# Kernel tuning notes

Hardware: AMD Instinct MI355X
Metric: run time of the kernel (lower is better)

The kernel has to match this reference:

```python
import math
import jax, jax.numpy as jnp
from jax import lax

D_MODEL = 2048
BATCH = 4
SEQ = 2048
DEPTH = 2
DEC_BATCH = 128
DEC_SEQ = 4
PAST_LEN = 16384

N_META = 16
CHUNK = 64
N_EVEN = (DEPTH + 1) // 2
N_ODD = DEPTH // 2

H_A = 8
DK_A = 128
DV_A = 128
H_B = 4
DK_B = 128
DV_B = 256
EVEN_SIZES = (H_A * DK_A, H_A * DK_A, H_A * DV_A, H_A * DV_A, H_B * DK_B, H_B * DK_B, H_B * DV_B, H_B * DV_B)
EVEN_IN = sum(EVEN_SIZES)
EVEN_MIX = H_A * DV_A + H_B * DV_B

H_C = 16
P_C = 64
N_C = 128
G_C = 2
CONV_W = 4
DI_C = H_C * P_C
CONV_DIM = DI_C + 2 * G_C * N_C
H_D = 16
P_D = 64
DI_D = H_D * P_D
R_W = 64
R_A = 64
R_G = 160
RWKV_SIZES = (DI_D, DI_D, DI_D, R_W, R_A, R_G)
SHIFT_DIM = sum(RWKV_SIZES)
ODD_SIZES = (DI_C, CONV_DIM, H_C, SHIFT_DIM)
ODD_IN = sum(ODD_SIZES)
ODD_MIX = DI_C + DI_D

PEER_KEYS = 128
PEER_EXPERTS = PEER_KEYS * PEER_KEYS
PEER_HEADS = 8
PEER_TOPK = 16
PEER_QDIM = 256
PEER_BLOCK = 128

ALPHA = (2.0 * DEPTH) ** 0.25
BETA = (8.0 * DEPTH) ** -0.25
LN_EPS = 1e-5
RMS_EPS = 1e-6
RWKV_GN_EPS = 64e-5
ROPE_BASE = 10000.0
F32 = jnp.float32


def split_cols(a, sizes):
    out, start = [], 0
    for s in sizes:
        out.append(a[..., start:start + s])
        start += s
    return out


def layer_norm(x, g=None, b=None, eps=LN_EPS):
    xf = x.astype(F32)
    mu = jnp.mean(xf, -1, keepdims=True)
    var = jnp.mean(jnp.square(xf - mu), -1, keepdims=True)
    y = (xf - mu) * lax.rsqrt(var + eps)
    if g is not None:
        y = y * g + b
    return y.astype(x.dtype)


def rms_norm(x, g, eps=RMS_EPS):
    xf = x.astype(F32)
    return (xf * lax.rsqrt(jnp.mean(xf * xf, -1, keepdims=True) + eps) * g).astype(x.dtype)


def to_heads(a, h):
    bn, t, _ = a.shape
    return a.reshape(bn, t, h, -1).transpose(0, 2, 1, 3)


def rotary(x, pos):
    half = x.shape[-1] // 2
    inv = ROPE_BASE ** (-jnp.arange(half, dtype=F32) / half)
    ang = pos.astype(F32)[:, None] * inv
    cos, sin = jnp.cos(ang)[:, None, :], jnp.sin(ang)[:, None, :]
    x1, x2 = x[..., :half], x[..., half:]
    return jnp.concatenate([x1 * cos - x2 * sin, x1 * sin + x2 * cos], -1).astype(x.dtype)


def scalar_decay_chunk(q, k, v, logf, s0):
    L = q.shape[2]
    causal = jnp.tril(jnp.ones((L, L), dtype=bool))
    b = jnp.cumsum(logf.astype(F32), axis=-1)
    seg = jnp.exp(jnp.where(causal, b[..., :, None] - b[..., None, :], -jnp.inf))
    scores = jnp.einsum('bhtk,bhsk->bhts', q, k) * seg
    o = jnp.einsum('bhts,bhsv->bhtv', scores, v) + jnp.einsum('bhtk,bhkv->bhtv', q * jnp.exp(b)[..., None], s0)
    b_end = b[..., -1:]
    s = jnp.exp(b_end)[..., None] * s0 + jnp.einsum('bhsk,bhsv->bhkv', k * jnp.exp(b_end - b)[..., None], v)
    return o, s


def vector_decay_chunk(q, k, v, logf, s0):
    L = q.shape[2]
    causal = jnp.tril(jnp.ones((L, L), dtype=bool))
    b = jnp.cumsum(logf.astype(F32), axis=2)
    diff = b[:, :, :, None, :] - b[:, :, None, :, :]
    seg = jnp.exp(jnp.where(causal[:, :, None], diff, -jnp.inf))
    scores = jnp.einsum('bhtk,bhtsk,bhsk->bhts', q, seg, k)
    o = jnp.einsum('bhts,bhsv->bhtv', scores, v) + jnp.einsum('bhtk,bhkv->bhtv', q * jnp.exp(b), s0)
    b_end = b[:, :, -1:, :]
    s = jnp.exp(b_end[:, :, 0, :])[..., None] * s0 + jnp.einsum('bhsk,bhsv->bhkv', k * jnp.exp(b_end - b), v)
    return o, s


def run_chunks(chunk_fn, q, k, v, logf, s0, lead):
    T = q.shape[2]
    s = s0.astype(F32)
    parts = []
    if lead > 0:
        o_head, s = chunk_fn(q[:, :, :lead], k[:, :, :lead], v[:, :, :lead], logf[:, :, :lead], s)
        parts.append(o_head)
    rest = T - lead
    if rest > 0:
        n = rest // CHUNK

        def split(a):
            a = a[:, :, lead:]
            a = a.reshape(a.shape[:2] + (n, CHUNK) + a.shape[3:])
            return jnp.moveaxis(a, 2, 0)

        def step(carry, xs):
            o_c, carry = chunk_fn(xs[0], xs[1], xs[2], xs[3], carry)
            return carry, o_c

        s, o_rest = lax.scan(step, s, (split(q), split(k), split(v), split(logf)))
        o_rest = jnp.moveaxis(o_rest, 0, 2)
        parts.append(o_rest.reshape(o_rest.shape[:2] + (rest,) + o_rest.shape[4:]))
    return jnp.concatenate(parts, axis=2), s


def rwkv7_scan(r, decay, k, v, kk, a, s0):
    def step(s, inp):
        r_t, w_t, k_t, v_t, kk_t, a_t = inp
        sa = jnp.einsum('bhij,bhj->bhi', s, -kk_t)
        s = s * w_t[:, :, None, :] + sa[..., None] * (kk_t * a_t)[:, :, None, :] + v_t[..., None] * k_t[:, :, None, :]
        return s, jnp.einsum('bhij,bhj->bhi', s, r_t)

    xs = tuple(jnp.moveaxis(t.astype(F32), 1, 0) for t in (r, decay, k, v, kk, a))
    s, ys = lax.scan(step, s0.astype(F32), xs)
    return jnp.moveaxis(ys, 0, 1), s


def even_mixer(x, pos, lead, s_hgrn, s_ret, lb, w_in, norm_g, w_out):
    bn, T, _ = x.shape
    aq, af, ai, ag, bq, bk, bv, bg = split_cols(x @ w_in, EVEN_SIZES)
    af32 = af.astype(F32)
    log_f = jnp.log(lb + (1.0 - lb) * jax.nn.sigmoid(af32))
    k_a = (1.0 - lb) * jax.nn.sigmoid(-af32)
    o_a, s_hgrn_new = run_chunks(vector_decay_chunk, to_heads(jax.nn.silu(aq), H_A), to_heads(k_a, H_A),
                                 to_heads(ai, H_A), to_heads(log_f, H_A), s_hgrn, lead)
    o_a = rms_norm(o_a.transpose(0, 2, 1, 3), norm_g).reshape(bn, T, -1) * jax.nn.silu(ag)
    qb = rotary(bq.reshape(bn, T, H_B, DK_B), pos)
    kb = rotary(bk.reshape(bn, T, H_B, DK_B), pos) * DK_B ** -0.5
    log_gamma = jnp.log(1.0 - 2.0 ** (-5.0 - jnp.arange(H_B, dtype=F32)))
    log_f_b = jnp.broadcast_to(log_gamma[None, :, None], (bn, H_B, T))
    o_b, s_ret_new = run_chunks(scalar_decay_chunk, qb.transpose(0, 2, 1, 3), kb.transpose(0, 2, 1, 3),
                                to_heads(bv, H_B), log_f_b, s_ret, lead)
    o_b = layer_norm(o_b.transpose(0, 2, 1, 3)).reshape(bn, T, -1) * jax.nn.silu(bg)
    y = jnp.concatenate([o_a, o_b], -1) @ w_out
    return y, s_hgrn_new.astype(s_hgrn.dtype), s_ret_new.astype(s_ret.dtype)


def odd_mixer(x, lead, s_ssm, s_conv, s_wkv, s_shift, w, i):
    bn, T, _ = x.shape
    z, xbc, dt_raw, rw = split_cols(x @ w['odd_w_in'][i], ODD_SIZES)
    xpad = jnp.concatenate([s_conv.astype(xbc.dtype), xbc], axis=1)
    new_conv = xpad[:, -(CONV_W - 1):]
    cw = w['conv_w'][i]
    conv = w['conv_b'][i] + xpad[:, 0:T] * cw[0]
    for j in range(1, CONV_W):
        conv = conv + xpad[:, j:j + T] * cw[j]
    xc, bm, cm = split_cols(jax.nn.silu(conv), (DI_C, G_C * N_C, G_C * N_C))
    dt = jax.nn.softplus(dt_raw.astype(F32) + w['dt_bias'][i])
    log_f = jnp.transpose(dt * -jnp.exp(w['a_log'][i].astype(F32)), (0, 2, 1))
    xh = xc.reshape(bn, T, H_C, P_C)
    rep = H_C // G_C
    bh = jnp.repeat(bm.reshape(bn, T, G_C, N_C), rep, axis=2)
    ch = jnp.repeat(cm.reshape(bn, T, G_C, N_C), rep, axis=2)
    o_c, s_ssm_new = run_chunks(scalar_decay_chunk, ch.transpose(0, 2, 1, 3), bh.transpose(0, 2, 1, 3),
                                (xh * dt[..., None]).transpose(0, 2, 1, 3), log_f, s_ssm, lead)
    y_c = o_c.transpose(0, 2, 1, 3) + xh * w['d_skip'][i][:, None]
    y_c = (y_c.reshape(bn, T, DI_C) * jax.nn.silu(z)).reshape(bn, T, G_C, DI_C // G_C)
    y_c = rms_norm(y_c, w['ssm_norm_g'][i].reshape(G_C, DI_C // G_C)).reshape(bn, T, DI_C)
    prev = jnp.concatenate([s_shift[:, None].astype(rw.dtype), rw[:, :-1]], axis=1)
    new_shift = rw[:, -1]
    rw = rw + (prev - rw) * w['shift_mu'][i]
    r, k, v, dw, da, dg = split_cols(rw, RWKV_SIZES)
    w_log = -jax.nn.softplus(-(w['rwkv_w0'][i] + jnp.tanh(dw) @ w['rwkv_w2'][i]).astype(F32)) - 0.5
    decay = jnp.exp(-jnp.exp(w_log))
    a = jax.nn.sigmoid(w['rwkv_a0'][i] + da @ w['rwkv_a2'][i])
    g = jax.nn.sigmoid(dg) @ w['rwkv_g2'][i]

    def hd(t):
        return t.reshape(bn, T, H_D, P_D)

    kk = hd(k * w['rwkv_k_k'][i]).astype(F32)
    kk = kk / jnp.maximum(jnp.linalg.norm(kk, axis=-1, keepdims=True), 1e-12)
    k = k * (1.0 + (a - 1.0) * w['rwkv_k_a'][i])
    y_d, s_wkv_new = rwkv7_scan(hd(r), hd(decay), hd(k), hd(v), kk, hd(a), s_wkv)
    y_d = layer_norm(y_d, w['lnx_g'][i].reshape(H_D, P_D), w['lnx_b'][i].reshape(H_D, P_D), RWKV_GN_EPS)
    y_d = y_d + jnp.sum(hd(r) * hd(k) * w['rwkv_r_k'][i], -1, keepdims=True) * hd(v)
    y_d = y_d.reshape(bn, T, DI_D) * g
    y = jnp.concatenate([y_c, y_d], -1) @ w['odd_w_out'][i]
    return (y, s_ssm_new.astype(s_ssm.dtype), new_conv.astype(s_conv.dtype),
            s_wkv_new.astype(s_wkv.dtype), new_shift.astype(s_shift.dtype))


def peer(x, w_query, sub_keys, u_tab, v_tab):
    bn, T, _ = x.shape
    xt = x.reshape(-1, D_MODEL)
    M = xt.shape[0]
    q = (xt @ w_query).reshape(M, PEER_HEADS, 2, PEER_QDIM // 2)
    s = jnp.einsum('mhcd,hcnd->mhcn', q, sub_keys).astype(F32)
# ... rest of the reference not shown
```

## Files before the change

kernel.hip:

```cpp
#include <hip/hip_runtime.h>
#include <hip/hip_bf16.h>
#include <hip/hip_cooperative_groups.h>
#include <cstdio>
#include <cmath>
namespace cg = cooperative_groups;

#define DEVI __device__ __forceinline__
typedef unsigned short u16;
using bf16x8 = __attribute__((ext_vector_type(8))) short;
using f32x4 = __attribute__((ext_vector_type(4))) float;
using u32x4 = __attribute__((ext_vector_type(4))) unsigned int;

constexpr int D = 2048;
constexpr int TP = 2064;
constexpr int MPR = 8256;
constexpr int M = 8768;
constexpr int MP = 8832;
constexpr int N0 = 7168;
constexpr int N1 = 6016;
constexpr float ALPHA = 1.41421356237f;

constexpr size_t SZ_TAB = (size_t)16384 * 2048 * 2;
constexpr size_t OFF_UB = 0;
constexpr size_t OFF_VB = OFF_UB + SZ_TAB;
constexpr size_t OFF_WIN0 = OFF_VB + SZ_TAB;
constexpr size_t OFF_WOUT0 = OFF_WIN0 + (size_t)N0 * 2048 * 2;
constexpr size_t OFF_WQ0 = OFF_WOUT0 + (size_t)2048 * 2048 * 2;
constexpr size_t OFF_KEY0 = OFF_WQ0 + (size_t)2048 * 2048 * 2;
constexpr size_t OFF_WIN1 = OFF_KEY0 + (size_t)16 * 128 * 128 * 2;
constexpr size_t OFF_WOUT1 = OFF_WIN1 + (size_t)N1 * 2048 * 2;
constexpr size_t OFF_WQ1 = OFF_WOUT1 + (size_t)2048 * 2048 * 2;
constexpr size_t OFF_KEY1 = OFF_WQ1 + (size_t)2048 * 2048 * 2;
constexpr size_t OFF_W2T = OFF_KEY1 + (size_t)16 * 128 * 128 * 2;
constexpr size_t OFF_A2T = OFF_W2T + (size_t)1024 * 64 * 2;
constexpr size_t OFF_G2T = OFF_A2T + (size_t)1024 * 64 * 2;
constexpr size_t OFF_LB = OFF_G2T + (size_t)1024 * 192 * 2;
constexpr size_t OFF_INVREV = OFF_LB + 1024 * 4;
constexpr size_t OFF_XF = OFF_INVREV + 64 * 8;
constexpr size_t OFF_XB = OFF_XF + (size_t)MP * 2048 * 4;
constexpr size_t OFF_PROJ = OFF_XB + (size_t)MP * 2048 * 2;
constexpr size_t OFF_GOUT = OFF_PROJ + (size_t)MP * N0 * 4;
constexpr size_t OFF_OMIX = OFF_GOUT + (size_t)MP * 2048 * 4;
constexpr size_t OFF_MIXB = OFF_OMIX + (size_t)MP * 2048 * 4;
constexpr size_t OFF_QB = OFF_MIXB + (size_t)MP * 2048 * 2;
constexpr size_t OFF_RKV = OFF_QB + (size_t)MP * 2048 * 2;
constexpr size_t OFF_DEC = OFF_RKV + (size_t)MP * 3072 * 4;
constexpr size_t OFF_AA = OFF_DEC + (size_t)MP * 1024 * 4;
constexpr size_t OFF_GG = OFF_AA + (size_t)MP * 1024 * 4;
constexpr size_t OFF_LRA = OFF_GG + (size_t)MP * 1024 * 4;
constexpr size_t OFF_LRB = OFF_LRA + (size_t)MP * 64 * 2;
constexpr size_t OFF_LRG = OFF_LRB + (size_t)MP * 64 * 2;
constexpr size_t OFF_DTA = OFF_LRG + (size_t)MP * 192 * 2;
constexpr size_t OFF_BON = OFF_DTA + (size_t)MP * 64 * 4;
constexpr size_t OFF_USC = OFF_BON + (size_t)MP * 16 * 4;
constexpr size_t OFF_VSC = OFF_USC + 16384 * 4;
constexpr size_t OFF_BAR = OFF_VSC + 16384 * 4;
constexpr size_t WS_TOTAL = OFF_BAR + 3456 * 4;
static_assert(WS_TOTAL <= (size_t)1 << 30, "workspace too large");

constexpr size_t O_YP = 0;
constexpr size_t O_YS = O_YP + (size_t)4 * 2048 * 2048;
constexpr size_t O_HGP = O_YS + (size_t)128 * 4 * 2048;
constexpr size_t O_HGS = O_HGP + (size_t)4 * 8 * 128 * 128;
constexpr size_t O_RTP = O_HGS + (size_t)128 * 8 * 128 * 128;
constexpr size_t O_RTS = O_RTP + (size_t)4 * 4 * 128 * 256;
constexpr size_t O_SSP = O_RTS + (size_t)128 * 4 * 128 * 256;
constexpr size_t O_SSS = O_SSP + (size_t)4 * 16 * 128 * 64;
constexpr size_t O_CVP = O_SSS + (size_t)128 * 16 * 128 * 64;
constexpr size_t O_CVS = O_CVP + (size_t)4 * 3 * 1536;
constexpr size_t O_WKP = O_CVS + (size_t)128 * 3 * 1536;
constexpr size_t O_WKS = O_WKP + (size_t)4 * 16 * 64 * 64;
constexpr size_t O_SHP = O_WKS + (size_t)128 * 16 * 64 * 64;
constexpr size_t O_SHS = O_SHP + (size_t)4 * 3360;

struct Params {
  const float* in[38];
  float* out;
  char* ws;
};
enum { I_XP = 0, I_XS, I_SHG, I_SRT, I_SSM, I_SCV, I_SWK, I_SSH, I_META, I_LNG, I_LNB, I_EWIN, I_LBL, I_HNG, I_EWOUT,
       I_OWIN, I_CVW, I_CVB, I_DTB, I_ALOG, I_DSK, I_SNG, I_MU, I_W0, I_W2, I_A0, I_A2, I_G2, I_KK, I_KA, I_RK,
       I_LXG, I_LXB, I_OWOUT, I_WQ, I_KEYS, I_PU, I_PV };

constexpr int SMEM_BYTES = 2 * 16 * 336 * 4 + 2 * 16 * 32 * 4;

DEVI u16 f2bf(float f) {
  unsigned u = __float_as_uint(f);
  u += 0x7fffu + ((u >> 16) & 1u);
  return (u16)(u >> 16);
}
DEVI unsigned pack2(float a, float b) { return (unsigned)f2bf(a) | ((unsigned)f2bf(b) << 16); }
DEVI float bflo(unsigned u) { return __uint_as_float(u << 16); }
DEVI float bfhi(unsigned u) { return __uint_as_float(u & 0xffff0000u); }
DEVI float sigmoidf_(float x) { return 1.0f / (1.0f + expf(-x)); }
DEVI float siluf_(float x) { return x / (1.0f + expf(-x)); }
DEVI float softplusf_(float x) { return fmaxf(x, 0.0f) + log1pf(expf(-fabsf(x))); }
DEVI float wsum(float v) {
#pragma unroll
  for (int o = 32; o > 0; o >>= 1) v += __shfl_xor(v, o, 64);
  return v;
}
DEVI float wmaxf_(float v) {
#pragma unroll
  for (int o = 32; o > 0; o >>= 1) v = fmaxf(v, __shfl_xor(v, o, 64));
  return v;
}
DEVI int wmini_(int v) {
#pragma unroll
  for (int o = 32; o > 0; o >>= 1) v = min(v, __shfl_xor(v, o, 64));
  return v;
}
template <int CTRL>
DEVI float dppf(float v) {
  return __int_as_float(__builtin_amdgcn_update_dpp(0, __float_as_int(v), CTRL, 0xF, 0xF, true));
}
DEVI float red8(float v) {
  v += dppf<0xB1>(v);
  v += dppf<0x4E>(v);
  v += dppf<0x141>(v);
  return v;
}
DEVI float red16(float v) {
  v = red8(v);
  v += dppf<0x140>(v);
  return v;
}
DEVI int row_pos(int row) { return row < MPR ? (row % TP) : (16384 + ((row - MPR) & 3)); }

DEVI void conv_bf16_flat(const float* __restrict__ src, u16* __restrict__ dst, size_t n4) {
  size_t stride = (size_t)gridDim.x * blockDim.x;
  for (size_t i = (size_t)blockIdx.x * blockDim.x + threadIdx.x; i < n4; i += stride) {
    float4 v = ((const float4*)src)[i];
    uint2 o;
    o.x = pack2(v.x, v.y);
    o.y = pack2(v.z, v.w);
    ((uint2*)dst)[i] = o;
  }
}

template <int MODE>
DEVI int colmap(int j) {
  if (MODE == 0) return j;
  if (MODE == 1) {
    if (j < 4096 || j >= 5120) return j;
    int hb = j & ~127, c = j & 127, span = c >> 6, p = c & 63;
    int d = (p < 32) ? (span * 32 + p) : (64 + span * 32 + (p - 32));
    return hb + d;
  }
  if (j < 2560) return j;
  if (j < 5920) return j + 16;
  if (j < 5936) return 2560 + (j - 5920);
  return -1;
}

template <int MODE>
DEVI void transpose_job(const float* __restrict__ src, int ldsrc, int Ksrc, u16* __restrict__ dst, int Kdst, int ndst,
                        float* smem) {
  int ktiles = Kdst / 64, ntiles = ndst / 64;
  int tid = threadIdx.x;
  for (int tile = blockIdx.x; tile < ktiles * ntiles; tile += gridDim.x) {
    int tn = tile / ktiles, tk = tile % ktiles;
    int j0 = tn * 64, k0 = tk * 64;
    int jj = tid & 63;
    int sc = colmap<MODE>(j0 + jj);
#pragma unroll
    for (int i = 0; i < 16; ++i) {
      int kk = i * 4 + (tid >> 6);
      float v = 0.f;
      if (sc >= 0 && (k0 + kk) < Ksrc) v = src[(size_t)(k0 + kk) * ldsrc + sc];
      smem[kk * 65 + jj] = v;
    }
    __syncthreads();
    int jr = tid >> 2, kq = (tid & 3) * 16;
    unsigned pk[8];
#pragma unroll
    for (int e = 0; e < 8; ++e) pk[e] = pack2(smem[(kq + 2 * e) * 65 + jr], smem[(kq + 2 * e + 1) * 65 + jr]);
    uint4* dp = (uint4*)(dst + (size_t)(j0 + jr) * Kdst + k0 + kq);
    dp[0] = make_uint4(pk[0], pk[1], pk[2], pk[3]);
    dp[1] = make_uint4(pk[4], pk[5], pk[6], pk[7]);
    __syncthreads();
  }
}

DEVI void phase0(const Params& p, float* smem) {
  char* ws = p.ws;
  conv_bf16_flat(p.in[I_KEYS], (u16*)(ws + OFF_KEY0), (size_t)16 * 128 * 128 / 4);
  conv_bf16_flat(p.in[I_KEYS] + (size_t)16 * 128 * 128, (u16*)(ws + OFF_KEY1), (size_t)16 * 128 * 128 / 4);
  transpose_job<1>(p.in[I_EWIN], N0, 2048, (u16*)(ws + OFF_WIN0), 2048, N0, smem);
  transpose_job<0>(p.in[I_EWOUT], 2048, 2048, (u16*)(ws + OFF_WOUT0), 2048, 2048, smem);
  transpose_job<0>(p.in[I_WQ], 2048, 2048, (u16*)(ws + OFF_WQ0), 2048, 2048, smem);
  transpose_job<0>(p.in[I_WQ] + (size_t)2048 * 2048, 2048, 2048, (u16*)(ws + OFF_WQ1), 2048, 2048, smem);
  transpose_job<2>(p.in[I_OWIN], 5936, 2048, (u16*)(ws + OFF_WIN1), 2048, N1, smem);
  transpose_job<0>(p.in[I_OWOUT], 2048, 2048, (u16*)(ws + OFF_WOUT1), 2048, 2048, smem);
  transpose_job<0>(p.in[I_W2], 1024, 64, (u16*)(ws + OFF_W2T), 64, 1024, smem);
  transpose_job<0>(p.in[I_A2], 1024, 64, (u16*)(ws + OFF_A2T), 64, 1024, smem);
  transpose_job<0>(p.in[I_G2], 1024, 160, (u16*)(ws + OFF_G2T), 192, 1024, smem);
  {
    float* XF = (float*)(ws + OFF_XF);
    u16* XB = (u16*)(ws + OFF_XB);
    size_t n4 = (size_t)MP * 512;
    size_t stride = (size_t)gridDim.x * blockDim.x;
    for (size_t i = (size_t)blockIdx.x * blockDim.x + threadIdx.x; i < n4; i += stride) {
      int row = (int)(i >> 9), c4 = (int)(i & 511);
      float4 v = make_float4(0.f, 0.f, 0.f, 0.f);
      if (row < MPR) {
        int b = row / TP, t = row % TP;
        const float* s = (t < 16) ? (p.in[I_META] + (size_t)t * D) : (p.in[I_XP] + ((size_t)b * 2048 + (t - 16)) * D);
        v = ((const float4*)s)[c4];
      } else if (row < M) {
        v = ((const float4*)(p.in[I_XS] + (size_t)(row - MPR) * D))[c4];
      }
      ((float4*)XF)[i] = v;
      uint2 o;
      o.x = pack2(v.x, v.y);
      o.y = pack2(v.z, v.w);
      ((uint2*)XB)[i] = o;
    }
  }
  if (blockIdx.x == 0) {
    float* LB = (float*)(ws + OFF_LB);
    const float* lg = p.in[I_LBL];
    for (int c = threadIdx.x; c < 1024; c += blockDim.x) {
      float a = lg[c], b = lg[1024 + c], d = lg[2048 + c];
      float m = fmaxf(a, fmaxf(b, d));
      float ea = expf(a - m), eb = expf(b - m), ed = expf(d - m);
      LB[c] = ea / (ea + eb + ed);
    }
    double* IR = (double*)(ws + OFF_INVREV);
    if (threadIdx.x < 64) {
      double d = (double)threadIdx.x;
      IR[threadIdx.x] = exp(-d * (9.210340371976184 / 64.0)) * 0.15915494309189535;
    }
  }
}

constexpr int G_LDS_STRIDE = 72;
template <class Epi>
DEVI void gemm_phase(const u16* __restrict__ A, int lda, int a_ntile_off, const u16* __restrict__ Bt, int K, int mtiles,
                     int ntiles, char* smem, Epi epi) {
  u16* SA = (u16*)smem;
  u16* SB = SA + 128 * G_LDS_STRIDE;
  const int tid = threadIdx.x, wid = tid >> 6, lane = tid & 63, wr = wid >> 1, wc = wid & 1, fr = lane & 15, fq = lane >> 4;
  const int ntot = mtiles * ntiles;
  const int nk = K / 64;
  for (int tile = blockIdx.x; tile < ntot; tile += gridDim.x) {
    int tm = tile / ntiles, tn = tile % ntiles;
    int brow = tm * 128, bcol = tn * 128;
    const u16* Ag = A + (size_t)brow * lda + (size_t)tn * a_ntile_off;
    const u16* Bg = Bt + (size_t)bcol * K;
    f32x4 acc[4][4];
#pragma unroll
    for (int m = 0; m < 4; ++m)
#pragma unroll
      for (int n = 0; n < 4; ++n) acc[m][n] = f32x4{0.f, 0.f, 0.f, 0.f};
    u32x4 ra[4], rb[4];
#pragma unroll
    for (int i = 0; i < 4; ++i) {
      int ch = tid + i * 256, r = ch >> 3, kc = ch & 7;
      ra[i] = *(const u32x4*)(Ag + (size_t)r * lda + kc * 8);
      rb[i] = *(const u32x4*)(Bg + (size_t)r * K + kc * 8);
    }
    for (int t = 0; t < nk; ++t) {
#pragma unroll
      for (int i = 0; i < 4; ++i) {
        int ch = tid + i * 256, r = ch >> 3, kc = ch & 7;
        *(u32x4*)(SA + r * G_LDS_STRIDE + kc * 8) = ra[i];
        *(u32x4*)(SB + r * G_LDS_STRIDE + kc * 8) = rb[i];
      }
      __syncthreads();
      if (t + 1 < nk) {
#pragma unroll
        for (int i = 0; i < 4; ++i) {
          int ch = tid + i * 256, r = ch >> 3, kc = ch & 7;
          ra[i] = *(const u32x4*)(Ag + (size_t)r * lda + (t + 1) * 64 + kc * 8);
          rb[i] = *(const u32x4*)(Bg + (size_t)r * K + (t + 1) * 64 + kc * 8);
        }
      }
#pragma unroll
      for (int kh = 0; kh < 2; ++kh) {
        bf16x8 At[4], Bl[4];
#pragma unroll
        for (int m = 0; m < 4; ++m)
          At[m] = *(const bf16x8*)(SA + (wr * 64 + m * 16 + fr) * G_LDS_STRIDE + kh * 32 + fq * 8);
#pragma unroll
        for (int n = 0; n < 4; ++n)
          Bl[n] = *(const bf16x8*)(SB + (wc * 64 + n * 16 + fr) * G_LDS_STRIDE + kh * 32 + fq * 8);
#pragma unroll
        for (int m = 0; m < 4; ++m)
#pragma unroll
          for (int n = 0; n < 4; ++n) acc[m][n] = __builtin_amdgcn_mfma_f32_16x16x32_bf16(At[m], Bl[n], acc[m][n], 0, 0, 0);
      }
      __syncthreads();
    }
#pragma unroll
    for (int m = 0; m < 4; ++m)
#pragma unroll
      for (int n = 0; n < 2; ++n)
#pragma unroll
        for (int j = 0; j < 4; ++j) {
          int row = brow + wr * 64 + m * 16 + fq * 4 + j;
          int col = bcol + wc * 64 + n * 16 + fr;
          epi(row, col, acc[m][n][j], acc[m][n + 2][j]);
        }
  }
}

struct Seg {
  int off;
  int ld;
  int n4;
};

template <int NS, int NF4, int RG>
DEVI void stage_init(const float* wsf, const Seg (&sg)[NS], int row0, int tid, const float* (&ptr)[RG], int (&ldv)[RG]) {
  asm volatile("" : "+v"(tid));
#pragma unroll
  for (int q = 0; q < RG; ++q) {
    int flat = tid + q * 256;
    int t = flat / NF4, f = flat % NF4;
    if (flat >= 16 * NF4) { t = 0; f = 0; }
    int off = 0, ld = 0, ff = f;
    bool done = false;
#pragma unroll
    for (int s = 0; s < NS; ++s) {
      bool here = (!done) && (ff < sg[s].n4);
      off = here ? (sg[s].off + (row0 + t) * sg[s].ld + ff * 4) : off;
      ld = here ? sg[s].ld : ld;
      ff = (done || here) ? ff : (ff - sg[s].n4);
      done = done || here;
    }
    ptr[q] = wsf + off;
    ldv[q] = ld;
  }
}
template <int NF4, int RG>
DEVI void stage_issue(const float* const (&ptr)[RG], const int (&ldv)[RG], int st, int nsteps, int tid, f32x4 (&rg)[RG]) {
#pragma unroll
  for (int q = 0; q < RG; ++q) {
    int flat = tid + q * 256;
    if (flat < nsteps * NF4) rg[q] = *(const f32x4*)(ptr[q] + (st * 16) * ldv[q]);
  }
}
template <int NF4, int RG>
DEVI void stage_commit(float* buf, int nsteps, int tid, const f32x4 (&rg)[RG]) {
#pragma unroll
  for (int q = 0; q < RG; ++q) {
    int flat = tid + q * 256;
    if (flat < nsteps * NF4) ((f32x4*)buf)[flat] = rg[q];
  }
}

template <int MODE>
DEVI void colrec_long(const float* wsf, const Seg (&sg)[4], int row0, int T, float gamma, float* outp, int ldo, float* stout, int st_ld,
                      float* smem) {
  constexpr int NF4 = 69, W = 276, RG = 5;
  const int tid = threadIdx.x, w = tid >> 6, lane = tid & 63, c = lane >> 4, s = lane & 15;
  float S[8];
#pragma unroll
  for (int i = 0; i < 8; ++i) S[i] = 0.f;
  float* buf0 = smem;
  float* buf1 = smem + 16 * 336;
  float* obuf = smem + 2 * 16 * 336;
  const int nst = (T + 15) / 16;
  f32x4 rg[RG];
  const float* sptr[RG];
  int sld[RG];
  stage_init<4, NF4, RG>(wsf, sg, row0, tid, sptr, sld);
  stage_issue<NF4, RG>(sptr, sld, 0, min(16, T), tid, rg);
  stage_commit<NF4, RG>(buf0, min(16, T), tid, rg);
  __syncthreads();
  auto step = [&](const float* sp, float* ob, int tt) {
    float4 a0 = *(const float4*)(sp + s * 8), a1 = *(const float4*)(sp + s * 8 + 4);
    float4 q0 = *(const float4*)(sp + 128 + s * 8), q1 = *(const float4*)(sp + 128 + s * 8 + 4);
    float a[8] = {a0.x, a0.y, a0.z, a0.w, a1.x, a1.y, a1.z, a1.w};
    float q[8] = {q0.x, q0.y, q0.z, q0.w, q1.x, q1.y, q1.z, q1.w};
    float val = sp[256 + w * 4 + c];
    float dA = gamma;
    if (MODE == 2) {
      val *= sp[272];
      dA = sp[273];
    }
    float o = 0.f;
#pragma unroll
    for (int i = 0; i < 8; ++i) {
      if (MODE == 0) S[i] = val + a[i] * (S[i] - val);
      else S[i] = dA * S[i] + a[i] * val;
      o += q[i] * S[i];
    }
    o = red16(o);
    if (s == 0) ob[tt * 16 + w * 4 + c] = o;
  };
#pragma unroll 1
  for (int st = 0; st < nst; ++st) {
    const int nthis = min(16, T - st * 16);
    const int nnext = min(16, T - (st + 1) * 16);
    if (st + 1 < nst) stage_issue<NF4, RG>(sptr, sld, st + 1, nnext, tid, rg);
    const float* b = (st & 1) ? buf1 : buf0;
    float* ob = obuf + (st & 1) * 512;
#pragma unroll 1
    for (int tt = 0; tt < nthis; tt += 4) {
      step(b + tt * W, ob, tt);
      step(b + (tt + 1) * W, ob, tt + 1);
      step(b + (tt + 2) * W, ob, tt + 2);
      step(b + (tt + 3) * W, ob, tt + 3);
    }
    if (st + 1 < nst) stage_commit<NF4, RG>((st & 1) ? buf0 : buf1, nnext, tid, rg);
    __syncthreads();
    if (tid < nthis * 4) {
      int t = tid >> 2, c4 = tid & 3;
      *(float4*)(outp + (size_t)(st * 16 + t) * ldo + c4 * 4) = *(const float4*)(ob + t * 16 + c4 * 4);
    }
  }
#pragma unroll
  for (int i = 0; i < 8; ++i) stout[(size_t)(s * 8 + i) * st_ld + w * 4 + c] = S[i];
  __syncthreads();
}

template <int MODE>
DEVI void colrec_short(const float* pa, int lda_, const float* pq, int ldq, const float* pc, int ldc, const float* pdt,
                       long row0, float gamma, const float* stin, float* stout, int st_ld, float* outp, int ldo,
                       float* smem) {
  const int tid = threadIdx.x, lane = tid & 63;
  const int wid = __builtin_amdgcn_readfirstlane(tid >> 6);
  const int k0 = wid * 32;
  float S[32];
#pragma unroll
  for (int i = 0; i < 32; ++i) S[i] = stin[(size_t)(k0 + i) * st_ld + lane];
#pragma unroll 1
  for (int t = 0; t < 4; ++t) {
    long row = row0 + t;
    float val = pc[(size_t)row * ldc + lane];
    float dA = gamma;
    if (MODE == 2) {
      val *= pdt[(size_t)row * 64];
      dA = pdt[(size_t)row * 64 + 1];
    }
    const float4* ap = (const float4*)(pa + (size_t)row * lda_ + k0);
    const float4* qp = (const float4*)(pq + (size_t)row * ldq + k0);
    float o = 0.f;
#pragma unroll
    for (int i4 = 0; i4 < 8; ++i4) {
      float4 av = ap[i4], qv = qp[i4];
      float a[4] = {av.x, av.y, av.z, av.w};
      float q[4] = {qv.x, qv.y, qv.z, qv.w};
#pragma unroll
      for (int e = 0; e < 4; ++e) {
        int i = i4 * 4 + e;
        if (MODE == 0) S[i] = val + a[e] * (S[i] - val);
        else S[i] = dA * S[i] + a[e] * val;
        o += q[e] * S[i];
      }
    }
    smem[(wid * 4 + t) * 64 + lane] = o;
  }
#pragma unroll
  for (int i = 0; i < 32; ++i) stout[(size_t)(k0 + i) * st_ld + lane] = S[i];
  __syncthreads();
  {
    int t = tid >> 6;
    float sum = smem[(0 * 4 + t) * 64 + lane] + smem[(1 * 4 + t) * 64 + lane] + smem[(2 * 4 + t) * 64 + lane] +
                smem[(3 * 4 + t) * 64 + lane];
    outp[(size_t)(row0 + t) * ldo + lane] = sum;
  }
  __syncthreads();
}

DEVI void rwkv_item(const float* wsf, const Seg (&sg)[6], int row0, int T, const float* stin, float* stout, float* outp, int ldo,
                    float* smem) {
  constexpr int NF4 = 84, W = 336, RG = 6;
  const int tid = threadIdx.x, w = tid >> 6, lane = tid & 63, rl = lane >> 4, sl = lane & 15;
  const int il = w * 4 + rl;
  float S[4];
  if (stin) {
    float4 v = *(const float4*)(stin + il * 64 + sl * 4);
    S[0] = v.x; S[1] = v.y; S[2] = v.z; S[3] = v.w;
  } else {
    S[0] = S[1] = S[2] = S[3] = 0.f;
  }
  float* buf0 = smem;
  float* buf1 = smem + 16 * 336;
  float* obuf = smem + 2 * 16 * 336;
  const int nst = (T + 15) / 16;
  f32x4 rg[RG];
  const float* sptr[RG];
  int sld[RG];
  stage_init<6, NF4, RG>(wsf, sg, row0, tid, sptr, sld);
  stage_issue<NF4, RG>(sptr, sld, 0, min(16, T), tid, rg);
  stage_commit<NF4, RG>(buf0, min(16, T), tid, rg);
  __syncthreads();
#pragma unroll 1
  for (int st = 0; st < nst; ++st) {
    const int nthis = min(16, T - st * 16);
    const int nnext = min(16, T - (st + 1) * 16);
    if (st + 1 < nst) stage_issue<NF4, RG>(sptr, sld, st + 1, nnext, tid, rg);
    const float* b = (st & 1) ? buf1 : buf0;
    float* ob = obuf + (st & 1) * 512;
#pragma unroll 4
    for (int tt = 0; tt < nthis; ++tt) {
      const float* sp = b + tt * W;
      float4 r4 = *(const float4*)(sp + sl * 4);
      float4 w4 = *(const float4*)(sp + 64 + sl * 4);
      float4 k4 = *(const float4*)(sp + 128 + sl * 4);
      float4 n4 = *(const float4*)(sp + 192 + sl * 4);
      float4 m4 = *(const float4*)(sp + 256 + sl * 4);
      float vi = sp[320 + il];
      float sa = S[0] * n4.x + S[1] * n4.y + S[2] * n4.z + S[3] * n4.w;
      sa = -red16(sa);
      S[0] = S[0] * w4.x + sa * m4.x + vi * k4.x;
      S[1] = S[1] * w4.y + sa * m4.y + vi * k4.y;
      S[2] = S[2] * w4.z + sa * m4.z + vi * k4.z;
      S[3] = S[3] * w4.w + sa * m4.w + vi * k4.w;
      float y = S[0] * r4.x + S[1] * r4.y + S[2] * r4.z + S[3] * r4.w;
      y = red16(y);
      if (sl == 0) ob[tt * 16 + il] = y;
    }
    if (st + 1 < nst) stage_commit<NF4, RG>((st & 1) ? buf0 : buf1, nnext, tid, rg);
    __syncthreads();
    if (tid < nthis * 4) {
      int t = tid >> 2, c4 = tid & 3;
      *(float4*)(outp + (size_t)(st * 16 + t) * ldo + c4 * 4) = *(const float4*)(ob + t * 16 + c4 * 4);
    }
  }
  *(float4*)(stout + il * 64 + sl * 4) = make_float4(S[0], S[1], S[2], S[3]);
  __syncthreads();
}

DEVI void phase_rec0(const Params& p, float* smem) {
  char* ws = p.ws;
  const float* PROJ = (const float*)(ws + OFF_PROJ);
  float* OMIX = (float*)(ws + OFF_OMIX);
  const float* wsf = (const float*)ws;
  constexpr int PO = (int)(OFF_PROJ / 4);
  for (int item = blockIdx.x; item < 4608; item += gridDim.x) {
    if (item < 256) {
      int b = item >> 6, h = (item >> 3) & 7, cb = item & 7;
      Seg sg[4] = {{PO + 1024 + h * 128, N0, 32}, {PO + h * 128, N0, 32}, {PO + 2048 + h * 128 + cb * 16, N0, 4},
                   {PO, N0, 1}};
      int row0 = b * TP;
      colrec_long<0>(wsf, sg, row0, TP, 0.f, OMIX + (size_t)row0 * 2048 + h * 128 + cb * 16, 2048,
                     p.out + O_HGP + (size_t)(b * 8 + h) * 128 * 128 + cb * 16, 128, smem);
    } else if (item < 512) {
      int it = item - 256;
      int b = it >> 6, h = (it >> 4) & 3, cb = it & 15;
      Seg sg[4] = {{PO + 4608 + h * 128, N0, 32}, {PO + 4096 + h * 128, N0, 32},
                   {PO + 5120 + h * 256 + cb * 16, N0, 4}, {PO, N0, 1}};
      int row0 = b * TP;
      float gamma = 1.0f - exp2f(-5.0f - (float)h);
      colrec_long<1>(wsf, sg, row0, TP, gamma, OMIX + (size_t)row0 * 2048 + 1024 + h * 256 + cb * 16, 2048,
                     p.out + O_RTP + (size_t)(b * 4 + h) * 128 * 256 + cb * 16, 256, smem);
    } else if (item < 2560) {
      int it = item - 512;
      int b = it >> 4, h = (it >> 1) & 7, cb = it & 1;
      long row0 = MPR + (long)b * 4;
      size_t so = (size_t)(b * 8 + h) * 128 * 128 + cb * 64;
      colrec_short<0>(PROJ + 1024 + h * 128, N0, PROJ + h * 128, N0, PROJ + 2048 + h * 128 + cb * 64, N0, nullptr, row0,
                      0.f, p.in[I_SHG] + so, p.out + O_HGS + so, 128, OMIX + h * 128 + cb * 64, 2048, smem);
    } else {
      int it = item - 2560;
      int b = it >> 4, h = (it >> 2) & 3, cb = it & 3;
      long row0 = MPR + (long)b * 4;
      size_t so = (size_t)(b * 4 + h) * 128 * 256 + cb * 64;
      float gamma = 1.0f - exp2f(-5.0f - (float)h);
      colrec_short<1>(PROJ + 4608 + h * 128, N0, PROJ + 4096 + h * 128, N0, PROJ + 5120 + h * 256 + cb * 64, N0, nullptr,
                      row0, gamma, p.in[I_SRT] + so, p.out + O_RTS + so, 256, OMIX + 1024 + h * 256 + cb * 64, 2048,
                      smem);
    }
  }
}

DEVI float4 ld4(const float* p) { return *(const float4*)p; }
DEVI void st_bf4(u16* p, float a, float b, float c, float d) {
  uint2 o;
  o.x = pack2(a, b);
  o.y = pack2(c, d);
  *(uint2*)p = o;
}
DEVI float rlf_(float v, int l) { return __int_as_float(__builtin_amdgcn_readlane(__float_as_int(v), l)); }
DEVI float wsum_u_(float v) {
  v = red16(v);
  return (rlf_(v, 0) + rlf_(v, 16)) + (rlf_(v, 32) + rlf_(v, 48));
}
DEVI float red32(float v) {
  v = red16(v);
  return v + __shfl_xor(v, 16, 64);
}
DEVI void phase_post0(const Params& p) {
  char* ws = p.ws;
  const float* PROJ = (const float*)(ws + OFF_PROJ);
  const float* OMIX = (const float*)(ws + OFF_OMIX);
  u16* MIXB = (u16*)(ws + OFF_MIXB);
  const float* ng = p.in[I_HNG];
  const int lane = threadIdx.x & 63;
  const int gw = blockIdx.x * 4 + (threadIdx.x >> 6), nw = gridDim.x * 4;
  const float4 g4 = ld4(ng + (lane & 31) * 4);
  for (int row = gw; row < M; row += nw) {
    const float* o = OMIX + (size_t)row * 2048;
    const float* pr = PROJ + (size_t)row * N0;
    u16* mo = MIXB + (size_t)row * 2048;
    float4 a[4], ga[4], bq[4], gb[4];
#pragma unroll
    for (int it = 0; it < 4; ++it) {
      int c = it * 256 + lane * 4;
      a[it] = ld4(o + c);
      ga[it] = ld4(pr + 3072 + c);
      bq[it] = ld4(o + 1024 + c);
      gb[it] = ld4(pr + 6144 + c);
    }
#pragma unroll
    for (int it = 0; it < 4; ++it) {
      int c = it * 256 + lane * 4;
      float ss = red32(a[it].x * a[it].x + a[it].y * a[it].y + a[it].z * a[it].z + a[it].w * a[it].w);
      float inv = rsqrtf(ss * (1.0f / 128.0f) + 1e-6f);
      st_bf4(mo + c, a[it].x * inv * g4.x * ga[it].x, a[it].y * inv * g4.y * ga[it].y, a[it].z * inv * g4.z * ga[it].z,
             a[it].w * inv * g4.w * ga[it].w);
      float mu = wsum_u_(bq[it].x + bq[it].y + bq[it].z + bq[it].w) * (1.0f / 256.0f);
      float dx = bq[it].x - mu, dy = bq[it].y - mu, dz = bq[it].z - mu, dw = bq[it].w - mu;
      float var = wsum_u_(dx * dx + dy * dy + dz * dz + dw * dw) * (1.0f / 256.0f);
      float iv = rsqrtf(var + 1e-5f);
      st_bf4(mo + 1024 + c, dx * iv * gb[it].x, dy * iv * gb[it].y, dz * iv * gb[it].z, dw * iv * gb[it].w);
    }
  }
}

DEVI void phase_ln(const Params& p, const float* addsrc, const float* g, const float* bta) {
  char* ws = p.ws;
  float* XF = (float*)(ws + OFF_XF);
  u16* XB = (u16*)(ws + OFF_XB);
  const int lane = threadIdx.x & 63;
  const int gw = blockIdx.x * 4 + (threadIdx.x >> 6), nw = gridDim.x * 4;
  for (int row = gw; row < M; row += nw) {
    float4* xr = (float4*)(XF + (size_t)row * 2048);
    const float4* ar = (const float4*)(addsrc + (size_t)row * 2048);
    float v[32];
    float s = 0.f;
#pragma unroll
    for (int i = 0; i < 8; ++i) {
      float4 x = xr[i * 64 + lane], a = ar[i * 64 + lane];
      v[i * 4 + 0] = ALPHA * x.x + a.x;
      v[i * 4 + 1] = ALPHA * x.y + a.y;
      v[i * 4 + 2] = ALPHA * x.z + a.z;
      v[i * 4 + 3] = ALPHA * x.w + a.w;
      s += v[i * 4 + 0] + v[i * 4 + 1] + v[i * 4 + 2] + v[i * 4 + 3];
    }
    float mu = wsum(s) * (1.0f / 2048.0f);
    float q = 0.f;
#pragma unroll
    for (int i = 0; i < 32; ++i) {
      v[i] -= mu;
      q += v[i] * v[i];
    }
    float inv = rsqrtf(wsum(q) * (1.0f / 2048.0f) + 1e-5f);
#pragma unroll
    for (int i = 0; i < 8; ++i) {
      float4 gg = ((const float4*)g)[i * 64 + lane], bb = ((const float4*)bta)[i * 64 + lane];
      float4 y;
      y.x = v[i * 4 + 0] * inv * gg.x + bb.x;
      y.y = v[i * 4 + 1] * inv * gg.y + bb.y;
      y.z = v[i * 4 + 2] * inv * gg.z + bb.z;
      y.w = v[i * 4 + 3] * inv * gg.w + bb.w;
      xr[i * 64 + lane] = y;
      uint2 o;
      o.x = pack2(y.x, y.y);
      o.y = pack2(y.z, y.w);
      ((uint2*)(XB + (size_t)row * 2048))[i * 64 + lane] = o;
    }
  }
}

typedef __attribute__((ext_vector_type(2))) __bf16 bf2_t;
typedef __attribute__((ext_vector_type(2))) float f32x2;
DEVI float dot2bf(unsigned a, unsigned b, float acc) {
  return __builtin_amdgcn_fdot2_f32_bf16(__builtin_bit_cast(bf2_t, a), __builtin_bit_cast(bf2_t, b), acc, false);
}
template <int CTRL>
DEVI int dppi(int v) {
  return __builtin_amdgcn_update_dpp(v, v, CTRL, 0xF, 0xF, false);
}
DEVI int wmax_i(int v) {
  v = max(v, dppi<0xB1>(v));
  v = max(v, dppi<0x4E>(v));
  v = max(v, dppi<0x141>(v));
  v = max(v, dppi<0x140>(v));
  int a = __builtin_amdgcn_readlane(v, 0), b = __builtin_amdgcn_readlane(v, 16);
  int c = __builtin_amdgcn_readlane(v, 32), d = __builtin_amdgcn_readlane(v, 48);
  return max(max(a, b), max(c, d));
}
DEVI float rlf(float v, int l) { return __int_as_float(__builtin_amdgcn_readlane(__float_as_int(v), l)); }
DEVI float wsum_u(float v) {
  v = red16(v);
  return (rlf(v, 0) + rlf(v, 16)) + (rlf(v, 32) + rlf(v, 48));
}
DEVI int fkey(float f) {
  int u = __float_as_int(f);
  return u ^ ((u >> 31) & 0x7fffffff);
}
DEVI float keyf(int k) { return __int_as_float(k ^ ((k >> 31) & 0x7fffffff)); }

DEVI void conv_fp8_rows(const float* __restrict__ src, unsigned char* __restrict__ dst, float* __restrict__ scales) {
  const int lane = threadIdx.x & 63;
  const int gw = blockIdx.x * 4 + (threadIdx.x >> 6), nw = gridDim.x * 4;
  for (int e = gw; e < 16384; e += nw) {
    const float* r = src + (size_t)e * 2048;
    float4 v[8];
    float am = 0.f;
#pragma unroll
    for (int q = 0; q < 8; ++q) {
      v[q] = *(const float4*)(r + (q >> 2) * 1024 + lane * 16 + (q & 3) * 4);
      am = fmaxf(am, fmaxf(fmaxf(fabsf(v[q].x), fabsf(v[q].y)), fmaxf(fabsf(v[q].z), fabsf(v[q].w))));
    }
    float amax = __int_as_float(wmax_i(__float_as_int(am)));
    float inv = (amax > 0.f) ? (440.0f / amax) : 0.f;
    float scale = (amax > 0.f) ? (amax * (1.0f / 440.0f)) : 1.0f;
#pragma unroll
    for (int j = 0; j < 2; ++j) {
      u32x4 o;
#pragma unroll
      for (int k = 0; k < 4; ++k) {
        float4 t = v[j * 4 + k];
        int pk = 0;
        pk = __builtin_amdgcn_cvt_pk_fp8_f32(t.x * inv, t.y * inv, pk, false);
        pk = __builtin_amdgcn_cvt_pk_fp8_f32(t.z * inv, t.w * inv, pk, true);
        o[k] = (unsigned)pk;
      }
      *(u32x4*)(dst + (size_t)e * 2048 + j * 1024 + lane * 16) = o;
    }
    if (lane == 0) scales[e] = scale;
  }
}

DEVI void phase_peer(const Params& p, int layer, bool final_out) {
  char* ws = p.ws;
  const float* SC = (const float*)(ws + OFF_GOUT);
  float* XF = (float*)(ws + OFF_XF);
  u16* XB = (u16*)(ws + OFF_XB);
  const unsigned char* UB = (const unsigned char*)(ws + OFF_UB);
  const unsigned char* VB = (const unsigned char*)(ws + OFF_VB);
  const float* USC = (const float*)(ws + OFF_USC);
  const float* VSC = (const float*)(ws + OFF_VSC);
  const float* g = p.in[I_LNG] + (size_t)(layer * 2 + 1) * D;
  const float* bta = p.in[I_LNB] + (size_t)(layer * 2 + 1) * D;
  const int lane = threadIdx.x & 63;
  const int gw = blockIdx.x * 4 + (threadIdx.x >> 6), nw = gridDim.x * 4;
  constexpr int KMIN = (int)0x80000000;
  for (int row = gw; row < M; row += nw) {
    const float* sr = SC + (size_t)row * 2048;
    int eidx0 = 0, eidx1 = 0;
    float gate0 = 0.f, gate1 = 0.f;
#pragma unroll 1
    for (int h = 0; h < 8; ++h) {
      const float* sp = sr + h * 256;
      int ka0 = (fkey(sp[lane]) & ~127) | (127 - lane);
      int kb0 = (fkey(sp[lane + 64]) & ~127) | (63 - lane);
      int ka1 = (fkey(sp[128 + lane]) & ~127) | (127 - lane);
      int kb1 = (fkey(sp[192 + lane]) & ~127) | (63 - lane);
      int my0 = KMIN, my1 = KMIN;
#pragma unroll 1
      for (int r = 0; r < 16; ++r) {
        int K0 = wmax_i(max(ka0, kb0));
        int K1 = wmax_i(max(ka1, kb1));
        my0 = (lane == r) ? K0 : my0;
        my1 = (lane == r) ? K1 : my1;
        ka0 = (ka0 == K0) ? KMIN : ka0;
        kb0 = (kb0 == K0) ? KMIN : kb0;
        ka1 = (ka1 == K1) ? KMIN : ka1;
        kb1 = (kb1 == K1) ? KMIN : kb1;
      }
      float ts0 = keyf(my0 & ~127), ts1 = keyf(my1 & ~127);
      int ti0 = 127 - (my0 & 127), ti1 = 127 - (my1 & 127);
      float s0 = __shfl(ts0, lane >> 2, 64);
      int jb = (lane & 3) * 4;
      int c0 = (fkey(s0 + __shfl(ts1, jb + 0, 64)) & ~255) | (255 - (lane * 4 + 0));
      int c1 = (fkey(s0 + __shfl(ts1, jb + 1, 64)) & ~255) | (255 - (lane * 4 + 1));
      int c2 = (fkey(s0 + __shfl(ts1, jb + 2, 64)) & ~255) | (255 - (lane * 4 + 2));
      int c3 = (fkey(s0 + __shfl(ts1, jb + 3, 64)) & ~255) | (255 - (lane * 4 + 3));
      int myk = KMIN;
#pragma unroll 1
      for (int r = 0; r < 16; ++r) {
        int K = wmax_i(max(max(c0, c1), max(c2, c3)));
        myk = (lane == r) ? K : myk;
        c0 = (c0 == K) ? KMIN : c0;
        c1 = (c1 == K) ? KMIN : c1;
        c2 = (c2 == K) ? KMIN : c2;
        c3 = (c3 == K) ? KMIN : c3;
      }
      float bs = keyf(myk & ~255);
      int bf = 255 - (myk & 255);
      int e = __shfl(ti0, (bf >> 4) & 15, 64) * 128 + __shfl(ti1, bf & 15, 64);
      float mx = rlf(bs, 0);
      float ev = (lane < 16) ? expf(bs - mx) : 0.f;
      float sm = wsum_u(ev);
      float gt = ev / sm;
      int e_b = __shfl(e, lane & 15, 64);
      float g_b = __shfl(gt, lane & 15, 64);
      if ((lane >> 4) == (h & 3)) {
        if (h < 4) {
          eidx0 = e_b;
          gate0 = g_b;
        } else {
          eidx1 = e_b;
          gate1 = g_b;
        }
      }
    }
    float dv0 = 0.f, dv1 = 0.f;
    {
      float xf[32];
      {
        const float4* xr = (const float4*)(XF + (size_t)row * 2048);
#pragma unroll
        for (int q = 0; q < 8; ++q) {
          float4 t = xr[(q >> 2) * 256 + lane * 4 + (q & 3)];
          xf[q * 4 + 0] = t.x; xf[q * 4 + 1] = t.y; xf[q * 4 + 2] = t.z; xf[q * 4 + 3] = t.w;
        }
      }
      constexpr int R = 8;
      u32x4 w[R][2];
      float sc[R];
      auto load_row = [&](int pidx, u32x4(&wr)[2], float& scv) {
        int src = (pidx < 64) ? eidx0 : eidx1;
        int e = __builtin_amdgcn_readlane(src, pidx & 63);
        const u32x4* ur = (const u32x4*)(UB + (size_t)e * 2048);
        wr[0] = ur[lane];
        wr[1] = ur[64 + lane];
// ... 618 lines not shown
```

Before: 5.052 ms.

## Double-buffer GEMM LDS, XCD-aware tile mapping, and deeper prefetch in recurrences

The GEMM phase now uses two LDS buffers, so one sync per k-step is enough, with two register sets prefetching two k-tiles ahead. Tiles are assigned per XCD in chunks so that neighbouring blocks on the same die share A/B rows in L2. The long column recurrence and the RWKV scan now keep two register stages in flight, issuing global loads two stages ahead. The cost is more register pressure, which may cut occupancy, and a larger LDS allocation, and the tile mapping assumes the grid size divides evenly into 8 dies.

```diff
diff --git a/kernel.hip b/kernel.hip
--- a/kernel.hip
+++ b/kernel.hip
@@ -82,7 +82,7 @@
        I_OWIN, I_CVW, I_CVB, I_DTB, I_ALOG, I_DSK, I_SNG, I_MU, I_W0, I_W2, I_A0, I_A2, I_G2, I_KK, I_KA, I_RK,
        I_LXG, I_LXB, I_OWOUT, I_WQ, I_KEYS, I_PU, I_PV };
 
-constexpr int SMEM_BYTES = 2 * 16 * 336 * 4 + 2 * 16 * 32 * 4;
+constexpr int SMEM_BYTES = 2 * 2 * 128 * 72 * 2;
 
 DEVI u16 f2bf(float f) {
   unsigned u = __float_as_uint(f);
@@ -235,17 +235,22 @@
 }
 
 constexpr int G_LDS_STRIDE = 72;
+constexpr int G_LDS_BUF = 2 * 128 * G_LDS_STRIDE;
 template <class Epi>
 DEVI void gemm_phase(const u16* __restrict__ A, int lda, int a_ntile_off, const u16* __restrict__ Bt, int K, int mtiles,
                      int ntiles, char* smem, Epi epi) {
-  u16* SA = (u16*)smem;
-  u16* SB = SA + 128 * G_LDS_STRIDE;
+  u16* S0 = (u16*)smem;
   const int tid = threadIdx.x, wid = tid >> 6, lane = tid & 63, wr = wid >> 1, wc = wid & 1, fr = lane & 15, fq = lane >> 4;
-  const int ntot = mtiles * ntiles;
   const int nk = K / 64;
-  for (int tile = blockIdx.x; tile < ntot; tile += gridDim.x) {
-    int tm = tile / ntiles, tn = tile % ntiles;
-    int brow = tm * 128, bcol = tn * 128;
+  const int xcd = blockIdx.x & 7, slot = blockIdx.x >> 3;
+  const int cw = (gridDim.x >> 3) >> 3;
+  const int lm = slot / cw, ln = slot - lm * cw;
+  const int ncn = (ntiles + cw - 1) / cw, ncm = (mtiles + 7) >> 3;
+  for (int ch = xcd; ch < ncn * ncm; ch += 8) {
+    const int cm = ch / ncn, cn = ch - cm * ncn;
+    const int tm = cm * 8 + lm, tn = cn * cw + ln;
+    if (tm >= mtiles || tn >= ntiles) continue;
+    const int brow = tm * 128, bcol = tn * 128;
     const u16* Ag = A + (size_t)brow * lda + (size_t)tn * a_ntile_off;
     const u16* Bg = Bt + (size_t)bcol * K;
     f32x4 acc[4][4];
@@ -253,44 +258,60 @@
     for (int m = 0; m < 4; ++m)
 #pragma unroll
       for (int n = 0; n < 4; ++n) acc[m][n] = f32x4{0.f, 0.f, 0.f, 0.f};
-    u32x4 ra[4], rb[4];
-#pragma unroll
-    for (int i = 0; i < 4; ++i) {
-      int ch = tid + i * 256, r = ch >> 3, kc = ch & 7;
-      ra[i] = *(const u32x4*)(Ag + (size_t)r * lda + kc * 8);
-      rb[i] = *(const u32x4*)(Bg + (size_t)r * K + kc * 8);
-    }
-    for (int t = 0; t < nk; ++t) {
+    u32x4 ra0[4], rb0[4], ra1[4], rb1[4];
+    auto gload = [&](int t, u32x4(&ra)[4], u32x4(&rb)[4]) {
 #pragma unroll
       for (int i = 0; i < 4; ++i) {
-        int ch = tid + i * 256, r = ch >> 3, kc = ch & 7;
+        int c = tid + i * 256, r = c >> 3, kc = c & 7;
+        ra[i] = *(const u32x4*)(Ag + (size_t)r * lda + t * 64 + kc * 8);
+        rb[i] = *(const u32x4*)(Bg + (size_t)r * K + t * 64 + kc * 8);
+      }
+    };
+    auto lwrite = [&](int buf, const u32x4(&ra)[4], const u32x4(&rb)[4]) {
+      u16* SA = S0 + buf * G_LDS_BUF;
+      u16* SB = SA + 128 * G_LDS_STRIDE;
+#pragma unroll
+      for (int i = 0; i < 4; ++i) {
+        int c = tid + i * 256, r = c >> 3, kc = c & 7;
         *(u32x4*)(SA + r * G_LDS_STRIDE + kc * 8) = ra[i];
         *(u32x4*)(SB + r * G_LDS_STRIDE + kc * 8) = rb[i];
       }
+    };
+    auto compute = [&](int buf) {
+      const u16* SA = S0 + buf * G_LDS_BUF;
+      const u16* SB = SA + 128 * G_LDS_STRIDE;
+#pragma unroll
+      for (int kh = 0; kh < 2; ++kh) {
+        bf16x8 At[4], Bl[4];
+#pragma unroll
+        for (int m = 0; m < 4; ++m)
+          At[m] = *(const bf16x8*)(SA + (wr * 64 + m * 16 + fr) * G_LDS_STRIDE + kh * 32 + fq * 8);
+#pragma unroll
+        for (int n = 0; n < 4; ++n)
+          Bl[n] = *(const bf16x8*)(SB + (wc * 64 + n * 16 + fr) * G_LDS_STRIDE + kh * 32 + fq * 8);
+#pragma unroll
+        for (int m = 0; m < 4; ++m)
+#pragma unroll
+          for (int n = 0; n < 4; ++n) acc[m][n] = __builtin_amdgcn_mfma_f32_16x16x32_bf16(At[m], Bl[n], acc[m][n], 0, 0, 0);
+        __builtin_amdgcn_sched_barrier(0);
+      }
+    };
+    gload(0, ra0, rb0);
+    if (nk > 1) gload(1, ra1, rb1);
+    lwrite(0, ra0, rb0);
+    __syncthreads();
+#pragma unroll 1
+    for (int t = 0; t < nk; t += 2) {
+      if (t + 2 < nk) gload(t + 2, ra0, rb0);
+      compute(0);
+      if (t + 1 < nk) lwrite(1, ra1, rb1);
       __syncthreads();
       if (t + 1 < nk) {
-#pragma unroll
-        for (int i = 0; i < 4; ++i) {
-          int ch = tid + i * 256, r = ch >> 3, kc = ch & 7;
-          ra[i] = *(const u32x4*)(Ag + (size_t)r * lda + (t + 1) * 64 + kc * 8);
-          rb[i] = *(const u32x4*)(Bg + (size_t)r * K + (t + 1) * 64 + kc * 8);
-        }
-      }
-#pragma unroll
-      for (int kh = 0; kh < 2; ++kh) {
-        bf16x8 At[4], Bl[4];
-#pragma unroll
-        for (int m = 0; m < 4; ++m)
-          At[m] = *(const bf16x8*)(SA + (wr * 64 + m * 16 + fr) * G_LDS_STRIDE + kh * 32 + fq * 8);
-#pragma unroll
-        for (int n = 0; n < 4; ++n)
-          Bl[n] = *(const bf16x8*)(SB + (wc * 64 + n * 16 + fr) * G_LDS_STRIDE + kh * 32 + fq * 8);
-#pragma unroll
-        for (int m = 0; m < 4; ++m)
-#pragma unroll
-          for (int n = 0; n < 4; ++n) acc[m][n] = __builtin_amdgcn_mfma_f32_16x16x32_bf16(At[m], Bl[n], acc[m][n], 0, 0, 0);
-      }
-      __syncthreads();
+        if (t + 3 < nk) gload(t + 3, ra1, rb1);
+        compute(1);
+        if (t + 2 < nk) lwrite(0, ra0, rb0);
+        __syncthreads();
+      }
     }
 #pragma unroll
     for (int m = 0; m < 4; ++m)
@@ -362,13 +383,10 @@
   float* buf1 = smem + 16 * 336;
   float* obuf = smem + 2 * 16 * 336;
   const int nst = (T + 15) / 16;
-  f32x4 rg[RG];
+  f32x4 rgA[RG], rgB[RG];
   const float* sptr[RG];
   int sld[RG];
   stage_init<4, NF4, RG>(wsf, sg, row0, tid, sptr, sld);
-  stage_issue<NF4, RG>(sptr, sld, 0, min(16, T), tid, rg);
-  stage_commit<NF4, RG>(buf0, min(16, T), tid, rg);
-  __syncthreads();
   auto step = [&](const float* sp, float* ob, int tt) {
     float4 a0 = *(const float4*)(sp + s * 8), a1 = *(const float4*)(sp + s * 8 + 4);
     float4 q0 = *(const float4*)(sp + 128 + s * 8), q1 = *(const float4*)(sp + 128 + s * 8 + 4);
@@ -390,13 +408,7 @@
     o = red16(o);
     if (s == 0) ob[tt * 16 + w * 4 + c] = o;
   };
-#pragma unroll 1
-  for (int st = 0; st < nst; ++st) {
-    const int nthis = min(16, T - st * 16);
-    const int nnext = min(16, T - (st + 1) * 16);
-    if (st + 1 < nst) stage_issue<NF4, RG>(sptr, sld, st + 1, nnext, tid, rg);
-    const float* b = (st & 1) ? buf1 : buf0;
-    float* ob = obuf + (st & 1) * 512;
+  auto run_stage = [&](const float* b, float* ob, int nthis) {
 #pragma unroll 1
     for (int tt = 0; tt < nthis; tt += 4) {
       step(b + tt * W, ob, tt);
@@ -404,11 +416,31 @@
       step(b + (tt + 2) * W, ob, tt + 2);
       step(b + (tt + 3) * W, ob, tt + 3);
     }
-    if (st + 1 < nst) stage_commit<NF4, RG>((st & 1) ? buf0 : buf1, nnext, tid, rg);
-    __syncthreads();
+  };
+  auto write_out = [&](const float* ob, int st, int nthis) {
     if (tid < nthis * 4) {
       int t = tid >> 2, c4 = tid & 3;
       *(float4*)(outp + (size_t)(st * 16 + t) * ldo + c4 * 4) = *(const float4*)(ob + t * 16 + c4 * 4);
+    }
+  };
+  auto nsteps = [&](int st) { return min(16, T - st * 16); };
+  stage_issue<NF4, RG>(sptr, sld, 0, nsteps(0), tid, rgA);
+  stage_commit<NF4, RG>(buf0, nsteps(0), tid, rgA);
+  if (nst > 1) stage_issue<NF4, RG>(sptr, sld, 1, nsteps(1), tid, rgB);
+  __syncthreads();
+#pragma unroll 1
+  for (int st = 0; st < nst; st += 2) {
+    if (st + 2 < nst) stage_issue<NF4, RG>(sptr, sld, st + 2, nsteps(st + 2), tid, rgA);
+    run_stage(buf0, obuf, nsteps(st));
+    if (st + 1 < nst) stage_commit<NF4, RG>(buf1, nsteps(st + 1), tid, rgB);
+    __syncthreads();
+    write_out(obuf, st, nsteps(st));
+    if (st + 1 < nst) {
+      if (st + 3 < nst) stage_issue<NF4, RG>(sptr, sld, st + 3, nsteps(st + 3), tid, rgB);
+      run_stage(buf1, obuf + 512, nsteps(st + 1));
+      if (st + 2 < nst) stage_commit<NF4, RG>(buf0, nsteps(st + 2), tid, rgA);
+      __syncthreads();
+      write_out(obuf + 512, st + 1, nsteps(st + 1));
     }
   }
 #pragma unroll
@@ -481,20 +513,11 @@
   float* buf1 = smem + 16 * 336;
   float* obuf = smem + 2 * 16 * 336;
   const int nst = (T + 15) / 16;
-  f32x4 rg[RG];
+  f32x4 rgA[RG], rgB[RG];
   const float* sptr[RG];
   int sld[RG];
   stage_init<6, NF4, RG>(wsf, sg, row0, tid, sptr, sld);
-  stage_issue<NF4, RG>(sptr, sld, 0, min(16, T), tid, rg);
-  stage_commit<NF4, RG>(buf0, min(16, T), tid, rg);
-  __syncthreads();
-#pragma unroll 1
-  for (int st = 0; st < nst; ++st) {
-    const int nthis = min(16, T - st * 16);
-    const int nnext = min(16, T - (st + 1) * 16);
-    if (st + 1 < nst) stage_issue<NF4, RG>(sptr, sld, st + 1, nnext, tid, rg);
-    const float* b = (st & 1) ? buf1 : buf0;
-    float* ob = obuf + (st & 1) * 512;
+  auto run_stage = [&](const float* b, float* ob, int nthis) {
 #pragma unroll 4
     for (int tt = 0; tt < nthis; ++tt) {
       const float* sp = b + tt * W;
@@ -514,11 +537,31 @@
       y = red16(y);
       if (sl == 0) ob[tt * 16 + il] = y;
     }
-    if (st + 1 < nst) stage_commit<NF4, RG>((st & 1) ? buf0 : buf1, nnext, tid, rg);
-    __syncthreads();
+  };
+  auto write_out = [&](const float* ob, int st, int nthis) {
     if (tid < nthis * 4) {
       int t = tid >> 2, c4 = tid & 3;
       *(float4*)(outp + (size_t)(st * 16 + t) * ldo + c4 * 4) = *(const float4*)(ob + t * 16 + c4 * 4);
+    }
+  };
+  auto nsteps = [&](int st) { return min(16, T - st * 16); };
+  stage_issue<NF4, RG>(sptr, sld, 0, nsteps(0), tid, rgA);
+  stage_commit<NF4, RG>(buf0, nsteps(0), tid, rgA);
+  if (nst > 1) stage_issue<NF4, RG>(sptr, sld, 1, nsteps(1), tid, rgB);
+  __syncthreads();
+#pragma unroll 1
+  for (int st = 0; st < nst; st += 2) {
+    if (st + 2 < nst) stage_issue<NF4, RG>(sptr, sld, st + 2, nsteps(st + 2), tid, rgA);
+    run_stage(buf0, obuf, nsteps(st));
+    if (st + 1 < nst) stage_commit<NF4, RG>(buf1, nsteps(st + 1), tid, rgB);
+    __syncthreads();
+    write_out(obuf, st, nsteps(st));
+    if (st + 1 < nst) {
+      if (st + 3 < nst) stage_issue<NF4, RG>(sptr, sld, st + 3, nsteps(st + 3), tid, rgB);
+      run_stage(buf1, obuf + 512, nsteps(st + 1));
+      if (st + 2 < nst) stage_commit<NF4, RG>(buf0, nsteps(st + 2), tid, rgA);
+      __syncthreads();
+      write_out(obuf + 512, st + 1, nsteps(st + 1));
     }
   }
   *(float4*)(stout + il * 64 + sl * 4) = make_float4(S[0], S[1], S[2], S[3]);
```

New measurement: 4.920 ms. -2.6%, faster.
